# Kernel tuning notes

Hardware: AMD Instinct MI355X
Metric: run time of the kernel (lower is better)

## Reference

```python
"""Hybrid parallel-branch decoder trunk (DEPTH layers) with three causal token mixers.

Each layer:
  xn = RMSNorm(h)
  one combined input projection xn @ W_in -> columns partitioned among
    branch A (gated short conv): x_in, B, C, z_A
    branch B (multi-scale causal pooling): u, z_B
    branch C (Conformer conv module): value, GLU gate, z_C
    merge gates: one D_MODEL-wide sigmoid gate per branch
  A: y_A = silu(z_A) * B * conv3(C * x_in)
  B: y_B = silu(z_B) * scale * groupwise_linear(trailing_mean_w(u) - u), w in (2,4,8,16)
  C: y_C = silu(z_C) * swish(LayerNorm(dwconv31(value * sigmoid(gate))))
  each branch projected to D_MODEL, merged = sum_b sigmoid(g_b) * proj_b(y_b)
  h = h + merged @ W_o
  h = h + sigmoid(h @ W_pg) * (p[i] @ W_pp)      (per-layer input embedding)
Final RMSNorm.

Inputs: x (BATCH, SEQ, D_MODEL), p (DEPTH, BATCH, SEQ, PLE_DIM), per-layer params stacked on a leading DEPTH axis.
Output: (BATCH, SEQ, D_MODEL).
"""
import jax, jax.numpy as jnp
from jax import lax

D_MODEL = 2048
BATCH = 4
SEQ = 2048
DEPTH = 2

BRANCH_WIDTH = 1024
N_BRANCH = 3
CONV_A_WIDTH = 3
POOL_WINDOWS = (2, 4, 8, 16)
N_POOL_GROUPS = len(POOL_WINDOWS)
POOL_GROUP_WIDTH = BRANCH_WIDTH // N_POOL_GROUPS
CONV_C_WIDTH = 31
PLE_DIM = 256
RMS_EPS = 1e-6
LN_EPS = 1e-5
N_BRANCH_SLICES = 9
IN_COLS = N_BRANCH_SLICES * BRANCH_WIDTH + N_BRANCH * D_MODEL


def rms_norm(x, g):
    xf = x.astype(jnp.float32)
    y = xf * lax.rsqrt(jnp.mean(xf * xf, axis=-1, keepdims=True) + RMS_EPS)
    return (y * g.astype(jnp.float32)).astype(x.dtype)


def layer_norm(x, g, b):
    xf = x.astype(jnp.float32)
    mu = jnp.mean(xf, axis=-1, keepdims=True)
    var = jnp.mean(jnp.square(xf - mu), axis=-1, keepdims=True)
    y = (xf - mu) * lax.rsqrt(var + LN_EPS)
    return (y * g.astype(jnp.float32) + b.astype(jnp.float32)).astype(x.dtype)


def causal_dwconv(x, w):
    k = w.shape[0]
    return lax.conv_general_dilated(
        x, w.astype(x.dtype)[:, None, :], window_strides=(1,),
        padding=[(k - 1, 0)], dimension_numbers=("NWC", "WIO", "NWC"),
        feature_group_count=x.shape[-1])


def causal_multiscale_pool(u):
    s = u.shape[1]
    uf = u.astype(jnp.float32)
    cs = jnp.cumsum(uf, axis=1)
    t = jnp.arange(1, s + 1, dtype=jnp.float32)
    outs = []
    for g, w in enumerate(POOL_WINDOWS):
        c = cs[:, :, g]
        shifted = jnp.pad(c, ((0, 0), (w, 0), (0, 0)))[:, :s]
        cnt = jnp.minimum(t, jnp.float32(w))[None, :, None]
        outs.append((c - shifted) / cnt)
    pooled = jnp.stack(outs, axis=2)
    return (pooled - uf).astype(u.dtype)


def hybrid_layer(h, p_i, norm_g, w_in, conv_a_w, pool_w, pool_scale, conv_c_w, conv_c_b,
                 ln_c_g, ln_c_b, w_branch_out, w_o, w_ple_gate, w_ple_proj):
    b, s, d = h.shape
    e = BRANCH_WIDTH
    xn = rms_norm(h, norm_g)
    proj = jnp.einsum("bsd,dc->bsc", xn, w_in)
    split_pts = [e * i for i in range(1, N_BRANCH_SLICES + 1)]
    a_in, a_b, a_c, a_z, b_in, b_z, c_val, c_gate, c_z, gates = jnp.split(proj, split_pts, axis=-1)

    y_a = a_b * causal_dwconv(a_c * a_in, conv_a_w) * jax.nn.silu(a_z)

    pooled = causal_multiscale_pool(b_in.reshape(b, s, N_POOL_GROUPS, POOL_GROUP_WIDTH))
    y_b = jnp.einsum("bsgi,gio->bsgo", pooled, pool_w).reshape(b, s, e)
    y_b = y_b * pool_scale * jax.nn.silu(b_z)

    v = c_val * jax.nn.sigmoid(c_gate)
    v = causal_dwconv(v, conv_c_w) + conv_c_b
    v = layer_norm(v, ln_c_g, ln_c_b)
    y_c = jax.nn.silu(v) * jax.nn.silu(c_z)

    branches = jnp.stack([y_a, y_b, y_c], axis=2)
    up = jnp.einsum("bsne,ned->bsnd", branches, w_branch_out)
    g = jax.nn.sigmoid(gates.reshape(b, s, N_BRANCH, d))
    merged = jnp.sum(g * up, axis=2)
    h = h + jnp.einsum("bsd,de->bse", merged, w_o)

    ple = jnp.einsum("bsp,pd->bsd", p_i, w_ple_proj)
    h = h + jax.nn.sigmoid(jnp.einsum("bsd,de->bse", h, w_ple_gate)) * ple
    return h


def setup_inputs(seed: int = 0) -> dict:
    key = jax.random.key(seed)
    ks = jax.random.split(key, 16)
    f32 = jnp.float32
    d, e = D_MODEL, BRANCH_WIDTH
    nrm = lambda k, shape, scale: jax.random.normal(k, shape, f32) * scale
    return {
        "x": nrm(ks[0], (BATCH, SEQ, d), 1.0),
        "p": nrm(ks[1], (DEPTH, BATCH, SEQ, PLE_DIM), 1.0),
        "norm_g": 1.0 + nrm(ks[2], (DEPTH, d), 0.05),
        "w_in": nrm(ks[3], (DEPTH, d, IN_COLS), d ** -0.5),
        "conv_a_w": nrm(ks[4], (DEPTH, CONV_A_WIDTH, e), CONV_A_WIDTH ** -0.5),
        "pool_w": nrm(ks[5], (DEPTH, N_POOL_GROUPS, POOL_GROUP_WIDTH, POOL_GROUP_WIDTH), POOL_GROUP_WIDTH ** -0.5),
        "pool_scale": 1.0 + nrm(ks[6], (DEPTH, e), 0.1),
        "conv_c_w": nrm(ks[7], (DEPTH, CONV_C_WIDTH, e), CONV_C_WIDTH ** -0.5),
        "conv_c_b": nrm(ks[8], (DEPTH, e), 0.02),
        "ln_c_g": 1.0 + nrm(ks[9], (DEPTH, e), 0.05),
        "ln_c_b": nrm(ks[10], (DEPTH, e), 0.02),
        "w_branch_out": nrm(ks[11], (DEPTH, N_BRANCH, e, d), e ** -0.5),
        "w_o": nrm(ks[12], (DEPTH, d, d), d ** -0.5),
        "w_ple_gate": nrm(ks[13], (DEPTH, d, d), d ** -0.5),
        "w_ple_proj": nrm(ks[14], (DEPTH, PLE_DIM, d), PLE_DIM ** -0.5),
        "final_norm_g": 1.0 + nrm(ks[15], (d,), 0.05),
    }


def reference(x, p, norm_g, w_in, conv_a_w, pool_w, pool_scale, conv_c_w, conv_c_b,
              ln_c_g, ln_c_b, w_branch_out, w_o, w_ple_gate, w_ple_proj, final_norm_g):
    h = x
    for i in range(DEPTH):
        h = hybrid_layer(h, p[i], norm_g[i], w_in[i], conv_a_w[i], pool_w[i], pool_scale[i],
                         conv_c_w[i], conv_c_b[i], ln_c_g[i], ln_c_b[i], w_branch_out[i],
                         w_o[i], w_ple_gate[i], w_ple_proj[i])
    return rms_norm(h, final_norm_g)
```

## Files before the change

### kernel.hip

```cpp
#include <hip/hip_runtime.h>
#include <hip/hip_cooperative_groups.h>
#include <cstdio>
#include <cstdint>
#include <utility>
namespace cg = cooperative_groups;

#define LAS __attribute__((address_space(3)))
typedef unsigned short bf16_t;
typedef short bf16x8 __attribute__((ext_vector_type(8)));
typedef float f32x4 __attribute__((ext_vector_type(4)));
typedef float f32x2 __attribute__((ext_vector_type(2)));
typedef unsigned u32x4 __attribute__((ext_vector_type(4)));
typedef unsigned u32x2 __attribute__((ext_vector_type(2)));

constexpr int MTOK = 8192, DM = 2048, EW = 1024, NC = 15360, PD = 256, SEQ = 2048, DEPTH = 2;
constexpr int YW = 3 * EW;
constexpr int NCO = 9 * EW;
constexpr int OQ = 0, OAB = EW, OBIN = 2 * EW, OBZ = 3 * EW, OV = 4 * EW, OCZ = 5 * EW;
constexpr int GATE_B0 = 12 * EW;
constexpr size_t ROWB = (size_t)NCO * 2;
constexpr float RMS_EPS = 1e-6f, LN_EPS = 1e-5f;

constexpr size_t WS_SSQ = 0;
constexpr size_t WS_BAR = 128 << 10;
constexpr size_t WS_WI = 1 << 20;
constexpr size_t SZ_WI = (size_t)NC * DM * 2;
constexpr size_t WS_WB = WS_WI + 2 * SZ_WI;
constexpr size_t SZ_WB = (size_t)DM * YW * 2;
constexpr size_t WS_WO = WS_WB + 2 * SZ_WB;
constexpr size_t SZ_WO = (size_t)DM * DM * 2;
constexpr size_t WS_WG = WS_WO + 2 * SZ_WO;
constexpr size_t WS_WP = WS_WG + 2 * SZ_WO;
constexpr size_t SZ_WP = (size_t)DM * PD * 2;
constexpr size_t WS_PW = WS_WP + 2 * SZ_WP;
constexpr size_t SZ_PW = (size_t)EW * 256 * 2;
constexpr size_t WS_PB = WS_PW + 2 * SZ_PW;
constexpr size_t SZ_PB = (size_t)MTOK * PD * 2;
constexpr size_t WS_PLE = WS_PB + 2 * SZ_PB;
constexpr size_t SZ_ACT = (size_t)MTOK * DM * 2;
constexpr size_t WS_HB0 = WS_PLE + 2 * SZ_ACT;
constexpr size_t WS_HB1 = WS_HB0 + SZ_ACT;
constexpr size_t WS_MG = WS_HB1 + SZ_ACT;
constexpr size_t WS_H = WS_MG + SZ_ACT;
constexpr size_t WS_PROJ0 = WS_H + 2 * SZ_ACT;
constexpr size_t SZ_PROJ = (size_t)MTOK * ROWB;
constexpr size_t WS_PROJ = WS_H;
constexpr size_t WS_POOL = WS_PROJ0 + (size_t)MTOK * NC * 2;
static_assert(WS_PROJ + DEPTH * SZ_PROJ <= WS_POOL, "projection buffers overlap the next region");
constexpr size_t WS_Y = WS_POOL + (size_t)MTOK * EW * 2;
constexpr size_t WS_END = WS_Y + (size_t)MTOK * YW * 2;

constexpr int LDS_BYTES = 147456;

typedef __bf16 bf16x2_t __attribute__((ext_vector_type(2)));
__device__ __forceinline__ unsigned cvt_pk_bf16(float lo, float hi) { const bf16x2_t r = __builtin_convertvector((f32x2){lo, hi}, bf16x2_t); return __builtin_bit_cast(unsigned, r); }
__device__ __forceinline__ float bf_lo(unsigned u) { return __uint_as_float(u << 16); }
__device__ __forceinline__ float bf_hi(unsigned u) { return __uint_as_float(u & 0xffff0000u); }
__device__ __forceinline__ f32x2 ld2(const bf16_t* p) { const unsigned u = *(const unsigned*)p; return (f32x2){bf_lo(u), bf_hi(u)}; }
__device__ __forceinline__ f32x2 un2(unsigned u) { return (f32x2){bf_lo(u), bf_hi(u)}; }
__device__ __forceinline__ void st2(bf16_t* p, f32x2 v) { *(unsigned*)p = cvt_pk_bf16(v.x, v.y); }
__device__ __forceinline__ float sigmoid_f(float x) { return __builtin_amdgcn_rcpf(1.0f + __builtin_amdgcn_exp2f(-1.4426950409f * x)); }
__device__ __forceinline__ float silu_f(float x) { return x * sigmoid_f(x); }
__device__ __forceinline__ u32x4 pack8(f32x4 a, f32x4 b) { u32x4 w; w.x = cvt_pk_bf16(a[0], a[1]); w.y = cvt_pk_bf16(a[2], a[3]); w.z = cvt_pk_bf16(b[0], b[1]); w.w = cvt_pk_bf16(b[2], b[3]); return w; }
__device__ __forceinline__ void unpack8(u32x4 g, f32x4& a, f32x4& b) { a = (f32x4){bf_lo(g.x), bf_hi(g.x), bf_lo(g.y), bf_hi(g.y)}; b = (f32x4){bf_lo(g.z), bf_hi(g.z), bf_lo(g.w), bf_hi(g.w)}; }

__device__ __forceinline__ unsigned pk_unorm8(f32x4 v) { const unsigned b0 = (unsigned)(v[0] * 255.0f + 0.5f), b1 = (unsigned)(v[1] * 255.0f + 0.5f), b2 = (unsigned)(v[2] * 255.0f + 0.5f), b3 = (unsigned)(v[3] * 255.0f + 0.5f); return b0 | (b1 << 8) | (b2 << 16) | (b3 << 24); }
__device__ __forceinline__ f32x4 un_unorm8(unsigned w) { return (f32x4){fmaxf((float)(w & 255u), 0.5f), fmaxf((float)((w >> 8) & 255u), 0.5f), fmaxf((float)((w >> 16) & 255u), 0.5f), fmaxf((float)(w >> 24), 0.5f)}; }
namespace pg8 {
constexpr int BM = 256, BK = 64, HALF = 128, HTB = HALF * BK * 2, STAGE_BYTES = 8 * HTB, NXCD = 8, WGM = 8;
__host__ __device__ __forceinline__ int lds_byte(int r, int c) { const int st = (r >> 4) * 2 + (c >> 5), rr = r & 15, cc = c & 31, ob = rr * 64 + cc * 2; return st * 1024 + (ob ^ (((ob >> 9) & 1) << 5)); }
__host__ __device__ __forceinline__ void stage_rc(int b, int& R, int& C) { const int st = b / 1024, sb = b % 1024, swz = sb ^ (((sb >> 9) & 1) << 5); R = (st >> 1) * 16 + swz / 64; C = (st & 1) * 32 + (swz % 64) / 2; }
__host__ __device__ __forceinline__ int perm32(int rho) { const int n = rho >> 4, i = rho & 15; return 8 * (i >> 2) + 4 * n + (i & 3); }

struct Unit { int pm, pn, half; };
struct Gemm { const bf16_t* A; const bf16_t* Bt; int lda, ldb, K, nM, nN, a_pn_off, lx, lr; };

struct StaticOrder {
    int nM, nN, nwg, G, c, lx, lr;
    __device__ void init(int nM_, int nN_, int G_, int c_) { nM = nM_; nN = nN_; nwg = nM * nN; G = G_; c = c_; lx = -1; lr = 0; }
    __device__ void map(int L, Unit& u) const {
        int wgid = L; { const int q = nwg / NXCD, r = nwg % NXCD, xcd = wgid % NXCD, off = wgid / NXCD; wgid = (xcd < r ? xcd * (q + 1) : r * (q + 1) + (xcd - r) * q) + off; }
        const int nig = WGM * nN, gid = wgid / nig, fm = gid * WGM, gsz = (nM - fm) < WGM ? (nM - fm) : WGM;
        u.pm = fm + ((wgid % nig) % gsz); u.pn = (wgid % nig) / gsz; u.half = 0;
    }
    __device__ bool next(int i, Unit& u) const {
        if (lx >= 0) { const int pn = i * 8 + (lr >> 2); if (pn >= nN) return false; u.pm = 4 * lx + (lr & 3); u.pn = pn; u.half = 0; return true; }
        const long L = (long)i * G + c; if (L >= nwg) return false; map((int)L, u); return true; }
};

struct HalfNOrder : StaticOrder {
    __device__ bool next(int i, Unit& u) const {
        if (lx >= 0) { if (i > 0) return false; const int rr = lr >> 2; u.pm = 4 * lx + (lr & 3); u.pn = rr >> 1; u.half = 1 + (rr & 1); return u.pn < nN; }
        const long L = (long)i * G + c; if (L >= 2L * nwg) return false;
        const int lab = (int)(L & 7), idx = (int)(L >> 3), ppl = nM >> 3, r = idx / ppl;
        u.pm = lab * ppl + idx % ppl; u.pn = r >> 1; u.half = 1 + (r & 1); return true;
    }
};

struct IdleOrder : StaticOrder {
    static constexpr int PREV_TILES = (MTOK / 256) * (NC / 256);
    __device__ bool next(int i, Unit& u) const {
        if (lx >= 0) { if (lr < 16) return false; const int idx = i * 16 + (lr - 16); if (idx >= 4 * nN) return false; u.pm = 4 * lx + (idx & 3); u.pn = idx >> 2; u.half = 0; return true; }
        const int busy = G / 2;
        if (c < busy) return false;
        const long L = (long)i * (G - busy) + (c - busy); if (L >= nwg) return false; map((int)L, u); return true;
    }
};

template <class Epi, class Order = StaticOrder, bool HALFN = false>
__device__ __forceinline__ void gemm_phase(LAS unsigned char* lds, const Gemm g, const Epi& E) {
    int tid = threadIdx.x; asm volatile("" : "+v"(tid));
    const int wid = __builtin_amdgcn_readfirstlane(tid >> 6), lane = tid & 63, wr = wid >> 2, wc = wid & 3, fr = lane & 15, fq = lane >> 4;
    const int K = g.K, nt = K / BK;
    Order S; S.init(g.nM, g.nN, (int)gridDim.x, (int)blockIdx.x); S.lx = g.lx; S.lr = g.lr;
    unsigned voffA[2], voffB[2];
#pragma unroll
    for (int i = 0; i < 2; ++i) { int R, C; stage_rc(tid * 16 + i * 8192, R, C); const int Rb = (R & ~31) + perm32(R & 31);
        voffA[i] = (unsigned)(R * g.lda + C) * 2u; voffB[i] = (unsigned)(Rb * g.ldb + C) * 2u; }
    const size_t kstep = (size_t)(BK * 2);
    const size_t hstepA = (size_t)HALF * g.lda * 2, hstepB = (size_t)HALF * g.ldb * 2;
    const size_t tstepA = 2 * hstepA, tstepB = 2 * hstepB;
    const unsigned ldsw = (unsigned)wid * 1024u;
    const int aoff = lds_byte(wr * 64 + fr, fq * 8), boff = lds_byte(wc * 32 + fr, fq * 8);
#define PG8_SA(b, h) (((b) * 2 + (h)) * HTB)
#define PG8_SB(b, h) ((4 + (b) * 2 + (h)) * HTB)
#define PG8_STAGE(bufoff, gbase, voff) do { _Pragma("unroll") for (int _i = 0; _i < 2; ++_i) \
        __builtin_amdgcn_global_load_lds((const unsigned*)((const char*)(gbase) + (voff)[_i]), (LAS unsigned*)(lds + (bufoff) + ldsw + _i * 8192), 16, 0, 0); } while (0)
#define PG8_LDA(dst, b, h) do { _Pragma("unroll") for (int m = 0; m < 4; ++m) _Pragma("unroll") for (int k = 0; k < 2; ++k) dst[m][k] = *(const LAS bf16x8*)(lds + PG8_SA(b, h) + aoff + m * 2048 + k * 1024); } while (0)
#define PG8_LDB(dst, b, h) do { _Pragma("unroll") for (int n = 0; n < 2; ++n) _Pragma("unroll") for (int k = 0; k < 2; ++k) dst[n][k] = *(const LAS bf16x8*)(lds + PG8_SB(b, h) + boff + n * 2048 + k * 1024); } while (0)
#define PG8_MMA(ai, bj, At, Bt) do { __builtin_amdgcn_s_setprio(1); _Pragma("unroll") for (int m = 0; m < 4; ++m) _Pragma("unroll") for (int n = 0; n < 2; ++n) _Pragma("unroll") for (int k = 0; k < 2; ++k) \
        acc[ai][bj][m][n] = __builtin_amdgcn_mfma_f32_16x16x32_bf16(Bt[n][k], At[m][k], acc[ai][bj][m][n], 0, 0, 0); __builtin_amdgcn_s_setprio(0); } while (0)
#define PG8_WAIT_V(n) asm volatile("s_waitcnt vmcnt(" #n ")" ::: "memory")
#define PG8_WAIT_L(n) asm volatile("s_waitcnt lgkmcnt(" #n ")" ::: "memory")
#define PG8_BAR __builtin_amdgcn_s_barrier()
#define PG8_SCHED __builtin_amdgcn_sched_barrier(0)
    Unit cur, nxt; int ui = 0;
    if (!S.next(0, cur)) return;
    f32x4 acc[2][2][4][2];
    if constexpr (Epi::INIT) E.init(acc, cur, wr, wc, fr, fq);
    else {
#pragma unroll
    for (int a = 0; a < 2; ++a)
#pragma unroll
        for (int b = 0; b < 2; ++b)
#pragma unroll
            for (int m = 0; m < 4; ++m)
#pragma unroll
                for (int n = 0; n < 2; ++n) acc[a][b][m][n] = (f32x4){0.f, 0.f, 0.f, 0.f};
    }
    bf16x8 At[4][2], B0[2][2], B1[2][2];
    const char* cA = (const char*)g.A + (size_t)cur.pm * tstepA + (size_t)cur.pn * g.a_pn_off * 2; const char* cB = (const char*)g.Bt + (size_t)cur.pn * tstepB + (HALFN ? (size_t)(cur.half - 1) * hstepB : (size_t)0);
    PG8_STAGE(PG8_SB(0, 0), cB, voffB); PG8_STAGE(PG8_SB(0, 1), cB + hstepB, voffB); PG8_STAGE(PG8_SA(0, 0), cA, voffA); PG8_STAGE(PG8_SA(0, 1), cA + hstepA, voffA);
    if (wr == 1) PG8_BAR;
    PG8_WAIT_V(2); PG8_BAR;
    PG8_STAGE(PG8_SB(1, 0), cB + kstep, voffB); PG8_STAGE(PG8_SA(1, 0), cA + kstep, voffA); PG8_STAGE(PG8_SB(1, 1), cB + hstepB + kstep, voffB);
    PG8_WAIT_V(6); PG8_BAR;
    for (;;) {
        const bool has_next = S.next(ui + 1, nxt);
        const char* nA = has_next ? (const char*)g.A + (size_t)nxt.pm * tstepA + (size_t)nxt.pn * g.a_pn_off * 2 : cA; const char* nB = has_next ? (const char*)g.Bt + (size_t)nxt.pn * tstepB + (HALFN ? (size_t)(nxt.half - 1) * hstepB : (size_t)0) : cB;
#pragma unroll 1
        for (int t = 0; t < nt; t += 2) {
            const bool last = (t == nt - 2);
            if constexpr (Epi::SEAMS) { if (t == Epi::SEAM0 || t == Epi::SEAM1) E.seam(acc, cur, t == Epi::SEAM0 ? 0 : 1, wr, wc, fr, fq); }
            const char* a1 = cA + (size_t)(t + 1) * kstep;
            const char* a2 = last ? nA : cA + (size_t)(t + 2) * kstep; const char* b2 = last ? nB : cB + (size_t)(t + 2) * kstep;
            const char* a3 = a2 + kstep; const char* b3 = b2 + kstep;
            PG8_LDB(B0, 0, 0); if constexpr (!HALFN) PG8_LDB(B1, 0, 1); PG8_SCHED; PG8_LDA(At, 0, 0); PG8_STAGE(PG8_SA(1, 1), a1 + hstepA, voffA);
            PG8_WAIT_V(8); PG8_WAIT_L(0); PG8_BAR; PG8_MMA(0, 0, At, B0); if constexpr (!HALFN) PG8_MMA(0, 1, At, B1); PG8_BAR; PG8_SCHED;
            PG8_LDA(At, 0, 1); PG8_STAGE(PG8_SB(0, 0), b2, voffB); PG8_STAGE(PG8_SB(0, 1), b2 + hstepB, voffB); PG8_STAGE(PG8_SA(0, 0), a2, voffA);
            PG8_WAIT_V(8); PG8_WAIT_L(0); PG8_BAR; PG8_MMA(1, 0, At, B0); if constexpr (!HALFN) PG8_MMA(1, 1, At, B1); PG8_BAR; PG8_SCHED;
            PG8_LDB(B0, 1, 0); if constexpr (!HALFN) PG8_LDB(B1, 1, 1); PG8_SCHED; PG8_LDA(At, 1, 0); PG8_STAGE(PG8_SA(0, 1), a2 + hstepA, voffA);
            PG8_WAIT_V(8); PG8_WAIT_L(0); PG8_BAR; PG8_MMA(0, 0, At, B0); if constexpr (!HALFN) PG8_MMA(0, 1, At, B1); PG8_BAR; PG8_SCHED;
            PG8_LDA(At, 1, 1); PG8_STAGE(PG8_SB(1, 0), b3, voffB); PG8_STAGE(PG8_SB(1, 1), b3 + hstepB, voffB); PG8_STAGE(PG8_SA(1, 0), a3, voffA);
            PG8_WAIT_V(8); PG8_WAIT_L(0); PG8_BAR; PG8_MMA(1, 0, At, B0); if constexpr (!HALFN) PG8_MMA(1, 1, At, B1); PG8_BAR; PG8_SCHED;
        }
        if (wr == 0) PG8_BAR;
        E(acc, cur, wr, wc, fr, fq);
        if (!has_next) break;
        if constexpr (Epi::INIT) E.init(acc, nxt, wr, wc, fr, fq);
        else {
#pragma unroll
        for (int a = 0; a < 2; ++a)
#pragma unroll
            for (int b = 0; b < 2; ++b)
#pragma unroll
                for (int m = 0; m < 4; ++m)
#pragma unroll
                    for (int n = 0; n < 2; ++n) acc[a][b][m][n] = (f32x4){0.f, 0.f, 0.f, 0.f};
        }
        cur = nxt; cA = nA; cB = nB; ++ui;
        if (wr == 1) PG8_BAR;
    }
    PG8_WAIT_V(0);
    PG8_BAR;
#undef PG8_SA
#undef PG8_SB
#undef PG8_STAGE
#undef PG8_LDA
#undef PG8_LDB
#undef PG8_MMA
#undef PG8_WAIT_V
#undef PG8_WAIT_L
#undef PG8_BAR
#undef PG8_SCHED
}
}
using pg8::Unit;

#define EPI_OPAQUE asm volatile("" : "+v"(fr), "+v"(fq));
#define EPI_ROWS_BEGIN _Pragma("unroll") for (int ai = 0; ai < 2; ++ai) _Pragma("unroll") for (int m = 0; m < 4; ++m) { const int row = u.pm * 256 + ai * 128 + wr * 64 + m * 16 + fr;
#define EPI_COLS_BEGIN _Pragma("unroll") for (int bj = 0; bj < 2; ++bj) { const int col = u.pn * 256 + bj * 128 + wc * 32 + 8 * fq;
#define EPI_END }

struct EpiProj {
    static constexpr bool SEAMS = false, INIT = false; static constexpr int SEAM0 = -1, SEAM1 = -1;
    bf16_t* P; const float* ssq; int pn0;
    __device__ __forceinline__ void seam(f32x4 (&)[2][2][4][2], const Unit&, int, int, int, int, int) const {}
    template <int ACT> __device__ __forceinline__ void body(f32x4 (&acc)[2][2][4][2], const Unit& u, int wr, int wc, int fr, int fq, int obase, const float (&rsv)[2][4]) const {
        EPI_ROWS_BEGIN
            const float rs = rsv[ai][m];
#pragma unroll
            for (int bj = 0; bj < 2; ++bj) { const int col = obase + bj * 128 + wc * 32 + 8 * fq;
                f32x4 v0 = acc[ai][bj][m][0] * rs, v1 = acc[ai][bj][m][1] * rs;
                if (ACT == 1) {
#pragma unroll
                    for (int j = 0; j < 4; ++j) { v0[j] = silu_f(v0[j]); v1[j] = silu_f(v1[j]); } }
                if (ACT == 2) {
#pragma unroll
                    for (int j = 0; j < 4; ++j) { v0[j] = sigmoid_f(v0[j]); v1[j] = sigmoid_f(v1[j]); } }
                __builtin_nontemporal_store(pack8(v0, v1), (u32x4*)(P + (size_t)row * NCO + col));
            }
        EPI_END
    }
    __device__ __forceinline__ void body_gate(f32x4 (&acc)[2][2][4][2], const Unit& u, int wr, int wc, int fr, int fq, int gbase, const float (&rsv)[2][4]) const {
        EPI_ROWS_BEGIN
            const float rs = rsv[ai][m];
#pragma unroll
            for (int bj = 0; bj < 2; ++bj) { if (u.half != 0 && bj == 1) continue;
                const int gcol = gbase + (bj + (u.half == 2 ? 1 : 0)) * 128 + wc * 32 + 8 * fq;
                f32x4 v0 = acc[ai][bj][m][0] * rs, v1 = acc[ai][bj][m][1] * rs;
#pragma unroll
                for (int j = 0; j < 4; ++j) { v0[j] = sigmoid_f(v0[j]); v1[j] = sigmoid_f(v1[j]); }
                u32x2 w; w.x = pk_unorm8(v0); w.y = pk_unorm8(v1);
                *(u32x2*)((unsigned char*)P + (size_t)row * ROWB + GATE_B0 + gcol) = w;
            }
        EPI_END
    }
    template <int ACT> __device__ __forceinline__ void body_pair(f32x4 (&acc)[2][2][4][2], const Unit& u, int wr, int wc, int fr, int fq, int obase, const float (&rsv)[2][4]) const {
        EPI_ROWS_BEGIN
            const float rs = rsv[ai][m]; const int col = obase + wc * 32 + 8 * fq;
            f32x4 a0 = acc[ai][0][m][0] * rs, a1 = acc[ai][0][m][1] * rs, b0 = acc[ai][1][m][0] * rs, b1 = acc[ai][1][m][1] * rs;
            if (ACT == 1) {
#pragma unroll
                for (int j = 0; j < 4; ++j) { b0[j] = silu_f(b0[j]); b1[j] = silu_f(b1[j]); } }
// ... 232 lines not shown
        asm volatile("" ::: "memory");
#pragma unroll
        for (int j = 0; j < 8; ++j) { const f32x4 v = xv[j]; s += (v[0] * v[0] + v[1] * v[1]) + (v[2] * v[2] + v[3] * v[3]);
            u32x2 w; w.x = cvt_pk_bf16(v[0], v[1]); w.y = cvt_pk_bf16(v[2], v[3]); o8[64 * j] = w; }
        s = wave_sum(s);
        if (lane == 0) { ssq[mrow] = s; ssq[MTOK + mrow] = 0.f; ssq[2 * MTOK + mrow] = 0.f; }
    }
    {
        const f32x4* ps = (const f32x4*)a.in[I_P]; u32x2* pd = (u32x2*)(ws + WS_PB);
        const size_t n4 = (size_t)DEPTH * MTOK * PD / 4, stride = (size_t)gridDim.x * 512;
        size_t i = (size_t)blockIdx.x * 512 + tid;
        for (; i + 3 * stride < n4; i += 4 * stride) { f32x4 v[4];
#pragma unroll
            for (int q = 0; q < 4; ++q) v[q] = __builtin_nontemporal_load(ps + i + q * stride);
            asm volatile("" ::: "memory");
#pragma unroll
            for (int q = 0; q < 4; ++q) { u32x2 w; w.x = cvt_pk_bf16(v[q][0], v[q][1]); w.y = cvt_pk_bf16(v[q][2], v[q][3]); pd[i + q * stride] = w; } }
        for (; i < n4; i += stride) { const f32x4 v = ps[i]; u32x2 w; w.x = cvt_pk_bf16(v[0], v[1]); w.y = cvt_pk_bf16(v[2], v[3]); pd[i] = w; }
    }
}

constexpr int TT = 16;
template <int H, int Q> __device__ __forceinline__ void red_one(float (&x)[2 * TT], bool up) { const float a = x[Q + H], b = x[Q]; const float keep = up ? a : b, send = up ? b : a; x[Q] = keep + __shfl_xor(send, H); }
template <int H, int... Q> __device__ __forceinline__ void red_step(float (&x)[2 * TT], int lane, std::integer_sequence<int, Q...>) { const bool up = (lane & H) != 0; (red_one<H, Q>(x, up), ...); }
__device__ __forceinline__ float wave_reduce32(float (&x)[2 * TT], int lane) {
    static_assert(TT == 16, "reduce written for 32 values");
    red_step<16>(x, lane, std::make_integer_sequence<int, 16>{});
    red_step<8>(x, lane, std::make_integer_sequence<int, 8>{});
    red_step<4>(x, lane, std::make_integer_sequence<int, 4>{});
    red_step<2>(x, lane, std::make_integer_sequence<int, 2>{});
    red_step<1>(x, lane, std::make_integer_sequence<int, 1>{});
    return x[0] + __shfl_xor(x[0], 32);
}
template <int W>
__device__ __forceinline__ void pool_branch(const bf16_t* __restrict__ Pb, bf16_t* __restrict__ out, bool first) {
    unsigned raw[W - 1 + TT];
#pragma unroll
    for (int j = 0; j < W - 1 + TT; ++j) { const int off = j - (W - 1); const int offc = (off < 0 && first) ? 0 : off;
        unsigned r = *(const unsigned*)(Pb + (ptrdiff_t)offc * NCO); if (off < 0 && first) r = 0u; raw[j] = r; }
    asm volatile("" ::: "memory");
    f32x2 S = (f32x2){0.f, 0.f};
#pragma unroll
    for (int j = 0; j < W - 1; ++j) S += un2(raw[j]);
#pragma unroll
    for (int i = 0; i < TT; ++i) {
        const f32x2 ui = un2(raw[i + W - 1]);
        S += ui;
        const float inv = (first && (i + 1 < W)) ? 1.0f / (float)(i + 1) : 1.0f / (float)W;
        st2(out + (size_t)i * EW, S * inv - ui);
        S -= un2(raw[i]);
    }
}
constexpr int CSTEPS = TT + 30;
template <int NDEAD, int B>
__device__ __forceinline__ void conv31_load(const bf16_t* __restrict__ Pt, unsigned (&cv)[8]) {
#pragma unroll
    for (int q = 0; q < 8; ++q) { const int JJ = 8 * B + q; if (JJ >= NDEAD && JJ < CSTEPS) cv[q] = *(const unsigned*)(Pt + (ptrdiff_t)(JJ - 30) * NCO + OV); }
}
template <int NDEAD, int B>
__device__ __forceinline__ void conv31_comp(const unsigned (&cv)[8], const f32x2 (&wk)[31], f32x2 (&acc)[TT]) {
#pragma unroll
    for (int q = 0; q < 8; ++q) { const int JJ = 8 * B + q; if (JJ >= NDEAD && JJ < CSTEPS) { const f32x2 v = un2(cv[q]);
#pragma unroll
        for (int i = 0; i < TT; ++i) { const int k = JJ - i; if (k >= 0 && k <= 30) acc[i] += wk[k] * v; } } }
}
#define MIX_ISSUED() asm volatile("" ::: "memory")
template <int NDEAD>
__device__ __forceinline__ void conv31_all(const bf16_t* __restrict__ Pt, const f32x2 (&wk)[31], f32x2 (&acc)[TT]) {
    static_assert(CSTEPS <= 48, "six batches of eight steps");
    unsigned cA[8], cB[8];
    conv31_load<NDEAD, 0>(Pt, cA); conv31_load<NDEAD, 1>(Pt, cB); MIX_ISSUED();
    conv31_comp<NDEAD, 0>(cA, wk, acc); conv31_load<NDEAD, 2>(Pt, cA); MIX_ISSUED();
    conv31_comp<NDEAD, 1>(cB, wk, acc); conv31_load<NDEAD, 3>(Pt, cB); MIX_ISSUED();
    conv31_comp<NDEAD, 2>(cA, wk, acc); conv31_load<NDEAD, 4>(Pt, cA); MIX_ISSUED();
    conv31_comp<NDEAD, 3>(cB, wk, acc); conv31_load<NDEAD, 5>(Pt, cB); MIX_ISSUED();
    conv31_comp<NDEAD, 4>(cA, wk, acc);
    conv31_comp<NDEAD, 5>(cB, wk, acc);
}

__device__ __forceinline__ void mixer_phase(const Args& a, int l, LAS unsigned char* lds, int tile0, int tstride, int tend) {
    int tid = threadIdx.x; asm volatile("" : "+v"(tid));
    const int lane = tid & 63, wave = __builtin_amdgcn_readfirstlane(tid >> 6);
    const int e0 = 2 * tid;
    const bf16_t* P = (const bf16_t*)(a.ws + WS_PROJ + (size_t)l * SZ_PROJ);
    bf16_t* Y = (bf16_t*)(a.ws + WS_Y);
    bf16_t* PO = (bf16_t*)(a.ws + WS_POOL);
    LAS float* red = (LAS float*)lds;
    LAS float* fin = (LAS float*)(lds + 1024);
    for (int ti = tile0; ti < tend; ti += tstride) {
        const int t0 = ti * TT, s0 = t0 % SEQ; const bool first = (s0 == 0);
        const bf16_t* Pt = P + (size_t)t0 * NCO + e0;
        {
            const float* cw = a.in[I_CAW] + (size_t)l * 3 * EW + e0;
            const f32x2 w0 = *(const f32x2*)cw, w1 = *(const f32x2*)(cw + EW), w2 = *(const f32x2*)(cw + 2 * EW);
            f32x2 q2 = (f32x2){0.f, 0.f}, q1 = (f32x2){0.f, 0.f};
            if (!first) { q2 = ld2(Pt - 2 * (ptrdiff_t)NCO + OQ); q1 = ld2(Pt - (ptrdiff_t)NCO + OQ); }
            unsigned rA[TT][2];
#pragma unroll
            for (int i = 0; i < TT; ++i) { const bf16_t* pr = Pt + (size_t)i * NCO; rA[i][0] = *(const unsigned*)(pr + OQ); rA[i][1] = *(const unsigned*)(pr + OAB); }
            MIX_ISSUED();
#pragma unroll
            for (int i = 0; i < TT; ++i) {
                const f32x2 q = un2(rA[i][0]), abz = un2(rA[i][1]);
                const f32x2 cv = w0 * q2 + w1 * q1 + w2 * q;
                st2(Y + (size_t)(t0 + i) * YW + e0, abz * cv);
                q2 = q1; q1 = q;
            }
        }
        asm volatile("" ::: "memory");
        {
            const bf16_t* Pb = Pt + OBIN; bf16_t* po = PO + (size_t)t0 * EW + e0;
            const int grp = wave >> 1;
            if (grp == 0) pool_branch<2>(Pb, po, first);
            else if (grp == 1) pool_branch<4>(Pb, po, first);
            else if (grp == 2) pool_branch<8>(Pb, po, first);
            else pool_branch<16>(Pb, po, first);
        }
        asm volatile("" ::: "memory");
        {
            const float* cw = a.in[I_CCW] + (size_t)l * 31 * EW + e0;
            f32x2 wk[31];
#pragma unroll
            for (int k = 0; k < 31; ++k) wk[k] = *(const f32x2*)(cw + (size_t)k * EW);
            const f32x2 bias = *(const f32x2*)(a.in[I_CCB] + (size_t)l * EW + e0);
            f32x2 acc[TT];
#pragma unroll
            for (int i = 0; i < TT; ++i) acc[i] = bias;
            if (s0 == 0) conv31_all<30>(Pt, wk, acc);
            else if (s0 == TT) conv31_all<30 - TT>(Pt, wk, acc);
            else conv31_all<0>(Pt, wk, acc);
            float st[2 * TT];
#pragma unroll
            for (int i = 0; i < TT; ++i) { st[2 * i] = acc[i].x + acc[i].y; st[2 * i + 1] = acc[i].x * acc[i].x + acc[i].y * acc[i].y; }
            const float tot = wave_reduce32(st, lane);
            __syncthreads();
            if (lane < 32) red[wave * 32 + lane] = tot;
            __syncthreads();
            if (tid < 32) { float s = 0.f;
#pragma unroll
                for (int w = 0; w < 8; ++w) s += red[w * 32 + tid];
                fin[tid] = s; }
            __syncthreads();
            const f32x2 lg = *(const f32x2*)(a.in[I_LNG] + (size_t)l * EW + e0), lb = *(const f32x2*)(a.in[I_LNB] + (size_t)l * EW + e0);
            unsigned rz[TT];
#pragma unroll
            for (int i = 0; i < TT; ++i) rz[i] = *(const unsigned*)(Pt + (size_t)i * NCO + OCZ);
            MIX_ISSUED();
#pragma unroll
            for (int i = 0; i < TT; ++i) {
                const float mean = fin[2 * i] * (1.0f / EW);
                const float var = fmaxf(fin[2 * i + 1] * (1.0f / EW) - mean * mean, 0.f);
                const float rstd = __builtin_amdgcn_rsqf(var + LN_EPS);
                f32x2 y = (acc[i] - mean) * rstd * lg + lb;
                y.x = silu_f(y.x); y.y = silu_f(y.y);
                st2(Y + (size_t)(t0 + i) * YW + 2 * EW + e0, y * un2(rz[i]));
            }
        }
    }
}

__device__ __forceinline__ void final_phase(const Args& a, int gw, int NGW, int row0, int row1) {
    int tid = threadIdx.x; asm volatile("" : "+v"(tid));
    const int lane = tid & 63, wave = tid >> 6;
    gw += wave;
    const float* ssq = (const float*)(a.ws + WS_SSQ) + 2 * MTOK;
    const bf16_t* HB = (const bf16_t*)(a.ws + WS_HB0);
    const f32x4* fg = (const f32x4*)a.in[I_FNG] + 2 * lane;
    for (int mrow = row0 + gw; mrow < row1; mrow += NGW) {
        const float rs = __builtin_amdgcn_rsqf(ssq[mrow] * (1.0f / DM) + RMS_EPS);
        const u32x4* hr = (const u32x4*)(HB + (size_t)mrow * DM) + lane; f32x4* orow = (f32x4*)(a.out + (size_t)mrow * DM) + 2 * lane;
        u32x4 hv[4];
#pragma unroll
        for (int j = 0; j < 4; ++j) hv[j] = hr[64 * j];
        asm volatile("" ::: "memory");
#pragma unroll
        for (int j = 0; j < 4; ++j) { f32x4 h0, h1; unpack8(hv[j], h0, h1); orow[128 * j] = h0 * rs * fg[128 * j]; orow[128 * j + 1] = h1 * rs * fg[128 * j + 1]; }
    }
}

#define XB_TMO      128
#define XB_XCNT(j)  (256  + 64 * (j))
#define XB_XSUB(j)  (1280 + 64 * (j))
#define XB_XGEN(j)  (2304 + 64 * (j))
#define XB_TOP      3328
#define XB_TOPGEN   3392
#define XCD_BAR_WORDS 3456
#define XB_SPIN_CAP (1u << 20)
__device__ __forceinline__ unsigned xb_ld(unsigned* p)              { return __hip_atomic_load(p, __ATOMIC_RELAXED, __HIP_MEMORY_SCOPE_AGENT); }
__device__ __forceinline__ unsigned xb_add(unsigned* p, unsigned v) { return __hip_atomic_fetch_add(p, v, __ATOMIC_RELAXED, __HIP_MEMORY_SCOPE_AGENT); }
__device__ __forceinline__ unsigned xb_xcc_id() { return (unsigned)__builtin_amdgcn_s_getreg((3 << 11) | 20) & 0xFu; }
#define XB_SPIN(cond, bar) do { unsigned _sp = 0; while (cond) { __builtin_amdgcn_s_sleep(1); \
    if ((++_sp & 255u) == 0u) { if (xb_ld(&(bar)[XB_TMO])) break; if (_sp > XB_SPIN_CAP) { atomicAdd(&(bar)[XB_TMO], 1u); break; } } } } while (0)
struct XcdBarrier { unsigned* bar; unsigned x; volatile LAS unsigned* st; };
__device__ __forceinline__ XcdBarrier xcd_barrier_post(unsigned* bar, volatile LAS unsigned* st) {
    XcdBarrier b; b.bar = bar; b.x = xb_xcc_id(); b.st = st;
    if (threadIdx.x == 0) st[2] = xb_add(&bar[XB_XCNT(b.x)], 1u);
    return b;
}
__device__ __forceinline__ void xcd_barrier_complete(unsigned* bar, unsigned x, unsigned& nloc, unsigned& nx) {
    const unsigned G = gridDim.x * gridDim.y * gridDim.z;
    unsigned sum, cnt, mine, sp = 0u;
    for (;;) {
        sum = 0u; cnt = 0u; mine = 0u;
#pragma unroll
        for (unsigned j = 0; j < 16; ++j) { const unsigned c = xb_ld(&bar[XB_XCNT(j)]); sum += c; cnt += (c > 0u) ? 1u : 0u; mine = (j == x) ? c : mine; }
        if (sum == G) break;
        __builtin_amdgcn_s_sleep(1);
        if ((++sp & 255u) == 0u) { if (xb_ld(&bar[XB_TMO])) break; if (sp > XB_SPIN_CAP) { atomicAdd(&bar[XB_TMO], 1u); break; } }
    }
    nloc = mine > 0u ? mine : 1u; nx = cnt > 0u ? cnt : 1u;
}
__device__ __forceinline__ void xcd_barrier(const XcdBarrier& b, bool local = false) {
    asm volatile("s_waitcnt vmcnt(0)" ::: "memory");
    __syncthreads();
    if (threadIdx.x == 0) {
        unsigned* bar = b.bar;
        __builtin_amdgcn_s_waitcnt(0);
        unsigned nloc = b.st[0], nx = b.st[1];
        if (nloc == 0u) { xcd_barrier_complete(bar, b.x, nloc, nx); b.st[0] = nloc; b.st[1] = nx; }
        const unsigned old = xb_add(&bar[XB_XSUB(b.x)], 1u);
        const unsigned gen = old / nloc;
        if (old + 1u == (gen + 1u) * nloc) {
            if (!local) {
            __builtin_amdgcn_fence(__ATOMIC_RELEASE, "agent");
            asm volatile("s_waitcnt vmcnt(0)" ::: "memory");
            const unsigned og = xb_add(&bar[XB_TOP], 1u);
            const unsigned tg = og / nx;
            if (og + 1u == (tg + 1u) * nx) xb_add(&bar[XB_TOPGEN], 1u);
            else XB_SPIN(xb_ld(&bar[XB_TOPGEN]) == tg, bar);
            }
            __builtin_amdgcn_fence(__ATOMIC_ACQUIRE, "agent");
            xb_add(&bar[XB_XGEN(b.x)], 1u);
            asm volatile("s_waitcnt vmcnt(0)" ::: "memory");
        } else {
            XB_SPIN(xb_ld(&bar[XB_XGEN(b.x)]) == gen, bar);
            __builtin_amdgcn_fence(__ATOMIC_ACQUIRE, "agent");
            asm volatile("s_waitcnt vmcnt(0)" ::: "memory");
        }
    }
    __syncthreads();
}

__global__ void __launch_bounds__(512, 2) fwd_megakernel(Args a) {
    extern __shared__ __attribute__((aligned(16))) unsigned char lds_raw[];
    LAS unsigned char* lds = (LAS unsigned char*)lds_raw;
    cg::grid_group grid = cg::this_grid();
    unsigned char* ws = a.ws;
    const int lo = a.ph_lo, hi = a.ph_hi;
#ifndef PH_MASK
#define PH_MASK 0xffff
#endif
#define KIND(b) ((PH_MASK >> (b)) & 1)
#define IN(k) (lo <= (k) && (k) < hi)
#define SEAM(k) do { if (IN(k) && IN((k) + 1)) { if (lo < 0) grid.sync(); else xcd_barrier(xb); } } while (0)
#define SEAML(k) do { if (IN(k) && IN((k) + 1)) xcd_barrier(xb, lx >= 0); } while (0)
    volatile LAS unsigned* xst = (volatile LAS unsigned*)(lds + LDS_BYTES - 16);
    if (threadIdx.x < 4) xst[threadIdx.x] = 0u;
    __syncthreads();
    XcdBarrier xb = xcd_barrier_post((unsigned*)(ws + WS_BAR), xst);
    float* ssq = (float*)(ws + WS_SSQ);
    bf16_t* hb0 = (bf16_t*)(ws + WS_HB0); bf16_t* hb1 = (bf16_t*)(ws + WS_HB1);
    bf16_t* Y = (bf16_t*)(ws + WS_Y); bf16_t* MG = (bf16_t*)(ws + WS_MG);

    if (IN(0) && KIND(0)) { p0_prologue(a, lds); __syncthreads(); }
    SEAM(0);
    int lx = -1, lr = 0;
    if (IN(0) && IN(1) && gridDim.x == 256u && xb.x < 8u) {
        unsigned* bar = (unsigned*)(ws + WS_BAR); bool even = true;
#pragma unroll
        for (unsigned j = 0; j < 16; ++j) { const unsigned cj = xb_ld(&bar[XB_XCNT(j)]); even = even && (cj == (j < 8u ? 32u : 0u)); }
        const unsigned rank = xst[2];
        if (even && rank < 32u) { lx = (int)xb.x; lr = (int)rank; }
    }
    lx = __builtin_amdgcn_readfirstlane(lx); lr = __builtin_amdgcn_readfirstlane(lr);
    for (int l = 0; l < DEPTH; ++l) {
        const int pb = 1 + 6 * l;
        bf16_t* PROJ = (bf16_t*)(ws + WS_PROJ + (size_t)l * SZ_PROJ);
        if (IN(pb) && KIND(2)) {
            constexpr int TFULL = NC / 256 - 4;
            { pg8::Gemm g{hb0, (const bf16_t*)(ws + WS_WI + l * SZ_WI), DM, DM, DM, MTOK / 256, TFULL, 0, lx, lr};
              EpiProj E{PROJ, ssq + l * MTOK, 0};
              pg8::gemm_phase<EpiProj>(lds, g, E); }
            { pg8::Gemm g{hb0, (const bf16_t*)(ws + WS_WI + l * SZ_WI) + (size_t)TFULL * 256 * DM, DM, DM, DM, MTOK / 256, 4, 0, lx, lr};
              EpiProj E{PROJ, ssq + l * MTOK, TFULL};
              pg8::gemm_phase<EpiProj, pg8::HalfNOrder, true>(lds, g, E); }
        }
        SEAM(pb);
        if (IN(pb + 1) && KIND(3)) {
            if (lx >= 0) mixer_phase(a, l, lds, lx * (MTOK / TT / 8) + lr, 32, (lx + 1) * (MTOK / TT / 8));
            else mixer_phase(a, l, lds, (int)blockIdx.x, (int)gridDim.x, MTOK / TT);
            __syncthreads(); }
        SEAML(pb + 1);
        if (IN(pb + 2) && KIND(4)) {
            pg8::Gemm g{(const bf16_t*)(ws + WS_POOL), (const bf16_t*)(ws + WS_PW + l * SZ_PW), EW, 256, 256, MTOK / 256, 4, 256, lx, lr};
            EpiPool E{Y, a.in[I_PS] + (size_t)l * EW, PROJ};
            pg8::gemm_phase<EpiPool>(lds, g, E);
            if (KIND(1)) {
                pg8::Gemm gq{(const bf16_t*)(ws + WS_PB + l * SZ_PB), (const bf16_t*)(ws + WS_WP + l * SZ_WP), PD, PD, PD, MTOK / 256, DM / 256, 0, lx, lr};
                EpiPlain Eq{(bf16_t*)(ws + WS_PLE + l * SZ_ACT), DM};
                pg8::gemm_phase<EpiPlain, pg8::IdleOrder>(lds, gq, Eq);
            }
        }
        SEAML(pb + 2);
        if (IN(pb + 3) && KIND(5)) {
            pg8::Gemm g{Y, (const bf16_t*)(ws + WS_WB + l * SZ_WB), YW, YW, YW, MTOK / 256, DM / 256, 0, lx, lr};
            EpiMerge E{PROJ, MG};
            pg8::gemm_phase<EpiMerge>(lds, g, E);
        }
        SEAML(pb + 3);
        if (IN(pb + 4) && KIND(6)) {
            pg8::Gemm g{MG, (const bf16_t*)(ws + WS_WO + l * SZ_WO), DM, DM, DM, MTOK / 256, DM / 256, 0, lx, lr};
            EpiWo E{l == 0 ? a.in[I_X] : (const float*)nullptr, hb0, hb1};
            pg8::gemm_phase<EpiWo>(lds, g, E);
        }
        SEAML(pb + 4);
        if (IN(pb + 5) && KIND(7)) {
            pg8::Gemm g{hb1, (const bf16_t*)(ws + WS_WG + l * SZ_WO), DM, DM, DM, MTOK / 256, DM / 256, 0, lx, lr};
            EpiGate E{hb1, (const bf16_t*)(ws + WS_PLE + l * SZ_ACT), hb0, ssq + (l + 1) * MTOK};
            pg8::gemm_phase<EpiGate>(lds, g, E);
        }
        SEAML(pb + 5);
    }
    if (IN(13) && KIND(8)) {
        if (lx >= 0) final_phase(a, lr * 8, 256, lx * 1024, lx * 1024 + 1024);
        else final_phase(a, (int)blockIdx.x * 8, (int)gridDim.x * 8, 0, MTOK);
    }
#undef IN
#undef SEAM
}

#ifndef MK_NLAUNCH
#define MK_NLAUNCH 1
#endif
extern "C" void kernel_launch(void* const* d_in, const int* in_sizes, int n_in, void* d_out, int out_size, void* d_ws, size_t ws_size, hipStream_t stream) {
    static int grid = 0;
    if (grid == 0) {
        if (n_in != 16 || ws_size < WS_END) { fprintf(stderr, "kernel_launch: expected 16 inputs and >= %zu bytes of workspace (got %d, %zu)\n", (size_t)WS_END, n_in, ws_size); grid = -1; return; }
        int dev = 0, cus = 0, per_cu = 0;
        hipGetDevice(&dev);
        hipDeviceGetAttribute(&cus, hipDeviceAttributeMultiprocessorCount, dev);
        if (hipFuncSetAttribute((const void*)fwd_megakernel, hipFuncAttributeMaxDynamicSharedMemorySize, LDS_BYTES) != hipSuccess) { fprintf(stderr, "kernel_launch: hipFuncSetAttribute failed\n"); grid = -1; return; }
        if (hipOccupancyMaxActiveBlocksPerMultiprocessor(&per_cu, (const void*)fwd_megakernel, 512, LDS_BYTES) != hipSuccess || per_cu < 1) { fprintf(stderr, "kernel_launch: occupancy query says %d\n", per_cu); per_cu = 1; }
        (void)hipGetLastError();
        grid = cus * 1;
        fprintf(stderr, "kernel_launch: grid %d (cus %d, per_cu %d)\n", grid, cus, per_cu);
    }
    if (grid < 0) return;
    if (hipMemsetAsync((char*)d_ws + WS_BAR, 0, XCD_BAR_WORDS * 4, stream) != hipSuccess) { fprintf(stderr, "kernel_launch: memset of the barrier words failed\n"); return; }
    Args a{};
    for (int i = 0; i < 16; ++i) a.in[i] = (const float*)d_in[i];
    a.out = (float*)d_out; a.ws = (unsigned char*)d_ws;
#if MK_NLAUNCH == 1
    a.ph_lo = 0; a.ph_hi = 14;
    { void* args[] = {&a}; hipError_t e = hipLaunchCooperativeKernel((const void*)fwd_megakernel, dim3(grid), dim3(512), args, LDS_BYTES, stream);
      if (e != hipSuccess) fprintf(stderr, "cooperative launch failed: %s (grid %d)\n", hipGetErrorString(e), grid); }
#else
    for (int ph = 0; ph < 14; ++ph) { a.ph_lo = ph; a.ph_hi = ph + 1; void* args[] = {&a};
        hipError_t e = hipLaunchCooperativeKernel((const void*)fwd_megakernel, dim3(grid), dim3(512), args, LDS_BYTES, stream);
        if (e != hipSuccess) { fprintf(stderr, "launch %d failed: %s\n", ph, hipGetErrorString(e)); break; } }
#endif
}
```

Before: 1.549 ms.

## Split-K the gate-column tail GEMM across workgroup pairs with partial-sum exchange

Replaces the half-N ordering for the last four gate-column tiles of the input projection with a split-K scheme. Each pair of workgroups in an XCD computes half of K, writes fp32 partials to scratch, syncs on an XCD barrier and combines them before the sigmoid/unorm8 epilogue. It also drops the per-layer projection buffers in favour of one shared buffer, and turns the final layer seam back into a full seam with a grid-strided final norm. The aim is to even out the tail imbalance of the projection phase, at the cost of extra barrier traffic and scratch writes.

```diff
diff --git a/kernel.hip b/kernel.hip
--- a/kernel.hip
+++ b/kernel.hip
@@ -42,11 +42,8 @@
 constexpr size_t WS_HB1 = WS_HB0 + SZ_ACT;
 constexpr size_t WS_MG = WS_HB1 + SZ_ACT;
 constexpr size_t WS_H = WS_MG + SZ_ACT;
-constexpr size_t WS_PROJ0 = WS_H + 2 * SZ_ACT;
-constexpr size_t SZ_PROJ = (size_t)MTOK * ROWB;
-constexpr size_t WS_PROJ = WS_H;
-constexpr size_t WS_POOL = WS_PROJ0 + (size_t)MTOK * NC * 2;
-static_assert(WS_PROJ + DEPTH * SZ_PROJ <= WS_POOL, "projection buffers overlap the next region");
+constexpr size_t WS_PROJ = WS_H + 2 * SZ_ACT;
+constexpr size_t WS_POOL = WS_PROJ + (size_t)MTOK * NC * 2;
 constexpr size_t WS_Y = WS_POOL + (size_t)MTOK * EW * 2;
 constexpr size_t WS_END = WS_Y + (size_t)MTOK * YW * 2;
 
@@ -97,6 +94,10 @@
     }
 };
 
+struct SplitKOrder : StaticOrder {
+    __device__ bool next(int i, Unit& u) const { if (i > 0 || lx < 0) return false; const int t = lr & 15; u.pm = 4 * lx + (t & 3); u.pn = t >> 2; u.half = lr >> 4; return true; }
+};
+
 struct IdleOrder : StaticOrder {
     static constexpr int PREV_TILES = (MTOK / 256) * (NC / 256);
     __device__ bool next(int i, Unit& u) const {
@@ -107,8 +108,9 @@
     }
 };
 
-template <class Epi, class Order = StaticOrder, bool HALFN = false>
+template <class Epi, class Order = StaticOrder, int MODE = 0>
 __device__ __forceinline__ void gemm_phase(LAS unsigned char* lds, const Gemm g, const Epi& E) {
+    constexpr bool HALFN = (MODE == 1), SPLITK = (MODE == 2);
     int tid = threadIdx.x; asm volatile("" : "+v"(tid));
     const int wid = __builtin_amdgcn_readfirstlane(tid >> 6), lane = tid & 63, wr = wid >> 2, wc = wid & 3, fr = lane & 15, fq = lane >> 4;
     const int K = g.K, nt = K / BK;
@@ -149,15 +151,16 @@
                 for (int n = 0; n < 2; ++n) acc[a][b][m][n] = (f32x4){0.f, 0.f, 0.f, 0.f};
     }
     bf16x8 At[4][2], B0[2][2], B1[2][2];
-    const char* cA = (const char*)g.A + (size_t)cur.pm * tstepA + (size_t)cur.pn * g.a_pn_off * 2; const char* cB = (const char*)g.Bt + (size_t)cur.pn * tstepB + (HALFN ? (size_t)(cur.half - 1) * hstepB : (size_t)0);
-    PG8_STAGE(PG8_SB(0, 0), cB, voffB); PG8_STAGE(PG8_SB(0, 1), cB + hstepB, voffB); PG8_STAGE(PG8_SA(0, 0), cA, voffA); PG8_STAGE(PG8_SA(0, 1), cA + hstepA, voffA);
+    const char* cA = (const char*)g.A + (size_t)cur.pm * tstepA + (size_t)cur.pn * g.a_pn_off * 2 + (SPLITK ? (size_t)cur.half * K * 2 + (cur.half ? hstepA : (size_t)0) : (size_t)0);
+    const ptrdiff_t hsA = (SPLITK && cur.half) ? -(ptrdiff_t)hstepA : (ptrdiff_t)hstepA; const char* cB = (const char*)g.Bt + (size_t)cur.pn * tstepB + (HALFN ? (size_t)(cur.half - 1) * hstepB : (size_t)0) + (SPLITK ? (size_t)cur.half * K * 2 : (size_t)0);
+    PG8_STAGE(PG8_SB(0, 0), cB, voffB); PG8_STAGE(PG8_SB(0, 1), cB + hstepB, voffB); PG8_STAGE(PG8_SA(0, 0), cA, voffA); PG8_STAGE(PG8_SA(0, 1), cA + hsA, voffA);
     if (wr == 1) PG8_BAR;
     PG8_WAIT_V(2); PG8_BAR;
     PG8_STAGE(PG8_SB(1, 0), cB + kstep, voffB); PG8_STAGE(PG8_SA(1, 0), cA + kstep, voffA); PG8_STAGE(PG8_SB(1, 1), cB + hstepB + kstep, voffB);
     PG8_WAIT_V(6); PG8_BAR;
     for (;;) {
         const bool has_next = S.next(ui + 1, nxt);
-        const char* nA = has_next ? (const char*)g.A + (size_t)nxt.pm * tstepA + (size_t)nxt.pn * g.a_pn_off * 2 : cA; const char* nB = has_next ? (const char*)g.Bt + (size_t)nxt.pn * tstepB + (HALFN ? (size_t)(nxt.half - 1) * hstepB : (size_t)0) : cB;
+        const char* nA = has_next ? (const char*)g.A + (size_t)nxt.pm * tstepA + (size_t)nxt.pn * g.a_pn_off * 2 + (SPLITK ? (size_t)nxt.half * K * 2 : (size_t)0) : cA; const char* nB = has_next ? (const char*)g.Bt + (size_t)nxt.pn * tstepB + (HALFN ? (size_t)(nxt.half - 1) * hstepB : (size_t)0) + (SPLITK ? (size_t)nxt.half * K * 2 : (size_t)0) : cB;
 #pragma unroll 1
         for (int t = 0; t < nt; t += 2) {
             const bool last = (t == nt - 2);
@@ -165,11 +168,11 @@
             const char* a1 = cA + (size_t)(t + 1) * kstep;
             const char* a2 = last ? nA : cA + (size_t)(t + 2) * kstep; const char* b2 = last ? nB : cB + (size_t)(t + 2) * kstep;
             const char* a3 = a2 + kstep; const char* b3 = b2 + kstep;
-            PG8_LDB(B0, 0, 0); if constexpr (!HALFN) PG8_LDB(B1, 0, 1); PG8_SCHED; PG8_LDA(At, 0, 0); PG8_STAGE(PG8_SA(1, 1), a1 + hstepA, voffA);
+            PG8_LDB(B0, 0, 0); if constexpr (!HALFN) PG8_LDB(B1, 0, 1); PG8_SCHED; PG8_LDA(At, 0, 0); PG8_STAGE(PG8_SA(1, 1), a1 + hsA, voffA);
             PG8_WAIT_V(8); PG8_WAIT_L(0); PG8_BAR; PG8_MMA(0, 0, At, B0); if constexpr (!HALFN) PG8_MMA(0, 1, At, B1); PG8_BAR; PG8_SCHED;
             PG8_LDA(At, 0, 1); PG8_STAGE(PG8_SB(0, 0), b2, voffB); PG8_STAGE(PG8_SB(0, 1), b2 + hstepB, voffB); PG8_STAGE(PG8_SA(0, 0), a2, voffA);
             PG8_WAIT_V(8); PG8_WAIT_L(0); PG8_BAR; PG8_MMA(1, 0, At, B0); if constexpr (!HALFN) PG8_MMA(1, 1, At, B1); PG8_BAR; PG8_SCHED;
-            PG8_LDB(B0, 1, 0); if constexpr (!HALFN) PG8_LDB(B1, 1, 1); PG8_SCHED; PG8_LDA(At, 1, 0); PG8_STAGE(PG8_SA(0, 1), a2 + hstepA, voffA);
+            PG8_LDB(B0, 1, 0); if constexpr (!HALFN) PG8_LDB(B1, 1, 1); PG8_SCHED; PG8_LDA(At, 1, 0); PG8_STAGE(PG8_SA(0, 1), a2 + hsA, voffA);
             PG8_WAIT_V(8); PG8_WAIT_L(0); PG8_BAR; PG8_MMA(0, 0, At, B0); if constexpr (!HALFN) PG8_MMA(0, 1, At, B1); PG8_BAR; PG8_SCHED;
             PG8_LDA(At, 1, 1); PG8_STAGE(PG8_SB(1, 0), b3, voffB); PG8_STAGE(PG8_SB(1, 1), b3 + hstepB, voffB); PG8_STAGE(PG8_SA(1, 0), a3, voffA);
             PG8_WAIT_V(8); PG8_WAIT_L(0); PG8_BAR; PG8_MMA(1, 0, At, B0); if constexpr (!HALFN) PG8_MMA(1, 1, At, B1); PG8_BAR; PG8_SCHED;
@@ -568,7 +571,7 @@
     int tid = threadIdx.x; asm volatile("" : "+v"(tid));
     const int lane = tid & 63, wave = __builtin_amdgcn_readfirstlane(tid >> 6);
     const int e0 = 2 * tid;
-    const bf16_t* P = (const bf16_t*)(a.ws + WS_PROJ + (size_t)l * SZ_PROJ);
+    const bf16_t* P = (const bf16_t*)(a.ws + WS_PROJ);
     bf16_t* Y = (bf16_t*)(a.ws + WS_Y);
     bf16_t* PO = (bf16_t*)(a.ws + WS_POOL);
     LAS float* red = (LAS float*)lds;
@@ -645,14 +648,14 @@
     }
 }
 
-__device__ __forceinline__ void final_phase(const Args& a, int gw, int NGW, int row0, int row1) {
+__device__ __forceinline__ void final_phase(const Args& a) {
     int tid = threadIdx.x; asm volatile("" : "+v"(tid));
     const int lane = tid & 63, wave = tid >> 6;
-    gw += wave;
+    const int gw = blockIdx.x * 8 + wave, NGW = gridDim.x * 8;
     const float* ssq = (const float*)(a.ws + WS_SSQ) + 2 * MTOK;
     const bf16_t* HB = (const bf16_t*)(a.ws + WS_HB0);
     const f32x4* fg = (const f32x4*)a.in[I_FNG] + 2 * lane;
-    for (int mrow = row0 + gw; mrow < row1; mrow += NGW) {
+    for (int mrow = gw; mrow < MTOK; mrow += NGW) {
         const float rs = __builtin_amdgcn_rsqf(ssq[mrow] * (1.0f / DM) + RMS_EPS);
         const u32x4* hr = (const u32x4*)(HB + (size_t)mrow * DM) + lane; f32x4* orow = (f32x4*)(a.out + (size_t)mrow * DM) + 2 * lane;
         u32x4 hv[4];
@@ -727,6 +730,51 @@
     __syncthreads();
 }
 
+struct EpiSplit {
+    static constexpr bool SEAMS = false, INIT = false; static constexpr int SEAM0 = -1, SEAM1 = -1;
+    bf16_t* P; const float* ssq; int pn0; float* part; XcdBarrier xb; int lx, lr;
+    __device__ __forceinline__ void seam(f32x4 (&)[2][2][4][2], const Unit&, int, int, int, int, int) const {}
+    __device__ __forceinline__ void operator()(f32x4 (&acc)[2][2][4][2], const Unit& u, int wr, int wc, int fr, int fq) const {
+        EPI_OPAQUE
+        const int tid = (wr * 4 + wc) * 64 + fq * 16 + fr;
+        f32x4* mine = (f32x4*)part + (size_t)(lx * 32 + lr) * 16 * 512 + tid;
+        const f32x4* theirs = (const f32x4*)part + (size_t)(lx * 32 + (lr ^ 16)) * 16 * 512 + tid;
+#pragma unroll
+        for (int bj = 0; bj < 2; ++bj)
+#pragma unroll
+            for (int m = 0; m < 4; ++m)
+#pragma unroll
+                for (int n = 0; n < 2; ++n) mine[(size_t)((bj * 4 + m) * 2 + n) * 512] = acc[1][bj][m][n];
+        xcd_barrier(xb, true);
+        f32x4 pv[2][4][2];
+#pragma unroll
+        for (int bj = 0; bj < 2; ++bj)
+#pragma unroll
+            for (int m = 0; m < 4; ++m)
+#pragma unroll
+                for (int n = 0; n < 2; ++n) pv[bj][m][n] = theirs[(size_t)((bj * 4 + m) * 2 + n) * 512];
+        const int rbase = u.pm * 256 + u.half * 128 + wr * 64 + fr;
+        float rsv[4];
+#pragma unroll
+        for (int m = 0; m < 4; ++m) rsv[m] = ssq[rbase + m * 16];
+        asm volatile("" ::: "memory");
+        const int gbase = (u.pn + pn0 - 36) * 256;
+#pragma unroll
+        for (int m = 0; m < 4; ++m) {
+            const int row = rbase + m * 16;
+            const float rs = __builtin_amdgcn_rsqf(rsv[m] * (1.0f / DM) + RMS_EPS);
+#pragma unroll
+            for (int bj = 0; bj < 2; ++bj) { const int gcol = gbase + bj * 128 + wc * 32 + 8 * fq;
+                f32x4 v0 = (acc[0][bj][m][0] + pv[bj][m][0]) * rs, v1 = (acc[0][bj][m][1] + pv[bj][m][1]) * rs;
+#pragma unroll
+                for (int j = 0; j < 4; ++j) { v0[j] = sigmoid_f(v0[j]); v1[j] = sigmoid_f(v1[j]); }
+                u32x2 w; w.x = pk_unorm8(v0); w.y = pk_unorm8(v1);
+                *(u32x2*)((unsigned char*)P + (size_t)row * ROWB + GATE_B0 + gcol) = w;
+            }
+        }
+    }
+};
+
 __global__ void __launch_bounds__(512, 2) fwd_megakernel(Args a) {
     extern __shared__ __attribute__((aligned(16))) unsigned char lds_raw[];
     LAS unsigned char* lds = (LAS unsigned char*)lds_raw;
@@ -746,7 +794,7 @@
     XcdBarrier xb = xcd_barrier_post((unsigned*)(ws + WS_BAR), xst);
     float* ssq = (float*)(ws + WS_SSQ);
     bf16_t* hb0 = (bf16_t*)(ws + WS_HB0); bf16_t* hb1 = (bf16_t*)(ws + WS_HB1);
-    bf16_t* Y = (bf16_t*)(ws + WS_Y); bf16_t* MG = (bf16_t*)(ws + WS_MG);
+    bf16_t* PROJ = (bf16_t*)(ws + WS_PROJ); bf16_t* Y = (bf16_t*)(ws + WS_Y); bf16_t* MG = (bf16_t*)(ws + WS_MG);
 
     if (IN(0) && KIND(0)) { p0_prologue(a, lds); __syncthreads(); }
     SEAM(0);
@@ -761,15 +809,19 @@
     lx = __builtin_amdgcn_readfirstlane(lx); lr = __builtin_amdgcn_readfirstlane(lr);
     for (int l = 0; l < DEPTH; ++l) {
         const int pb = 1 + 6 * l;
-        bf16_t* PROJ = (bf16_t*)(ws + WS_PROJ + (size_t)l * SZ_PROJ);
         if (IN(pb) && KIND(2)) {
             constexpr int TFULL = NC / 256 - 4;
             { pg8::Gemm g{hb0, (const bf16_t*)(ws + WS_WI + l * SZ_WI), DM, DM, DM, MTOK / 256, TFULL, 0, lx, lr};
               EpiProj E{PROJ, ssq + l * MTOK, 0};
               pg8::gemm_phase<EpiProj>(lds, g, E); }
-            { pg8::Gemm g{hb0, (const bf16_t*)(ws + WS_WI + l * SZ_WI) + (size_t)TFULL * 256 * DM, DM, DM, DM, MTOK / 256, 4, 0, lx, lr};
+            if (lx >= 0) {
+              pg8::Gemm g{hb0, (const bf16_t*)(ws + WS_WI + l * SZ_WI) + (size_t)TFULL * 256 * DM, DM, DM, DM / 2, MTOK / 256, 4, 0, lx, lr};
+              EpiSplit E{PROJ, ssq + l * MTOK, TFULL, (float*)(ws + WS_H), xb, lx, lr};
+              pg8::gemm_phase<EpiSplit, pg8::SplitKOrder, 2>(lds, g, E);
+            } else {
+              pg8::Gemm g{hb0, (const bf16_t*)(ws + WS_WI + l * SZ_WI) + (size_t)TFULL * 256 * DM, DM, DM, DM, MTOK / 256, 4, 0, lx, lr};
               EpiProj E{PROJ, ssq + l * MTOK, TFULL};
-              pg8::gemm_phase<EpiProj, pg8::HalfNOrder, true>(lds, g, E); }
+              pg8::gemm_phase<EpiProj, pg8::HalfNOrder, 1>(lds, g, E); }
         }
         SEAM(pb);
         if (IN(pb + 1) && KIND(3)) {
@@ -805,12 +857,9 @@
             EpiGate E{hb1, (const bf16_t*)(ws + WS_PLE + l * SZ_ACT), hb0, ssq + (l + 1) * MTOK};
             pg8::gemm_phase<EpiGate>(lds, g, E);
         }
-        SEAML(pb + 5);
-    }
-    if (IN(13) && KIND(8)) {
-        if (lx >= 0) final_phase(a, lr * 8, 256, lx * 1024, lx * 1024 + 1024);
-        else final_phase(a, (int)blockIdx.x * 8, (int)gridDim.x * 8, 0, MTOK);
-    }
+        SEAM(pb + 5);
+    }
+    if (IN(13) && KIND(8)) final_phase(a);
 #undef IN
 #undef SEAM
 }
```

Result: no change. 1.549 ms (-0.0%).
